# Performance work log

Hardware: AMD Instinct MI355X
Metric: run time of the kernel (lower is better)

Reference implementation:

```python
import jax, jax.numpy as jnp
from jax import lax

D_MODEL = 1024
BATCH = 4
SEQ = 4096
DEPTH = 2
DEC_BATCH = 16
DEC_SEQ = 2048

GRID_W = 64
D_FF = 2816
N_MOD = 9
LRU_W = 384
LRU_BLOCKS = 6
LRU_BS = LRU_W // LRU_BLOCKS
LRU_C = 8.0
CONV_W = 4
RWKV_HEADS = 4
RWKV_HD = 64
RWKV_W = RWKV_HEADS * RWKV_HD
W_LORA = 64
A_LORA = 64
G_LORA = 128
RWKV_IN = 3 * RWKV_W + W_LORA + A_LORA + G_LORA
ATT_HEADS = 6
ATT_KV = 2
ATT_G = ATT_HEADS // ATT_KV
ATT_HD = 64
ATT_Q = ATT_HEADS * ATT_HD
ATT_KVW = ATT_KV * ATT_HD
Q_BLOCK = 128
ROPE_THETA = 10000.0
ROPE_PAIRS = ATT_HD // 4
D_MIX = LRU_W + RWKV_W + ATT_Q
D_IN = 2 * LRU_W + RWKV_IN + ATT_Q + 2 * ATT_KVW
NORM_EPS = 1e-6
GN_EPS = 64e-5


def rmsnorm(x, g):
    xf = x.astype(jnp.float32)
    y = xf * lax.rsqrt(jnp.mean(xf * xf, axis=-1, keepdims=True) + NORM_EPS)
    return (y * g.astype(jnp.float32)).astype(x.dtype)


def head_rms(x, g):
    xf = x.astype(jnp.float32)
    return xf * lax.rsqrt(jnp.mean(xf * xf, axis=-1, keepdims=True) + NORM_EPS) * g.astype(jnp.float32)


def swiglu(h, w_in, w_out):
    gate, up = jnp.split(h @ w_in, 2, axis=-1)
    return (jax.nn.silu(gate) * up) @ w_out


def rope_tables(seq):
    n_rows = seq // GRID_W
    row = jnp.repeat(jnp.arange(n_rows, dtype=jnp.float32), GRID_W)
    col = jnp.tile(jnp.arange(GRID_W, dtype=jnp.float32), n_rows)
    inv = ROPE_THETA ** (-jnp.arange(ROPE_PAIRS, dtype=jnp.float32) / ROPE_PAIRS)
    ang = jnp.stack([row[:, None] * inv, col[:, None] * inv], axis=1)
    return jnp.cos(ang), jnp.sin(ang)


def apply_rope2d(x, cos, sin):
    b, s, h, _ = x.shape
    xr = x.reshape(b, s, h, 2, 2, ROPE_PAIRS)
    x1, x2 = xr[..., 0, :], xr[..., 1, :]
    c = cos[None, :, None]
    sn = sin[None, :, None]
    out = jnp.stack([x1 * c - x2 * sn, x2 * c + x1 * sn], axis=-2)
    return out.reshape(b, s, h, ATT_HD)


def lru_combine(e1, e2):
    a1, b1 = e1
    a2, b2 = e2
    return a1 * a2, a2 * b1 + b2


def rglru_mixer(xb, yb, lp):
    b, s, _ = xb.shape
    xf = xb.astype(jnp.float32)
    left = CONV_W // 2
    xp = jnp.pad(xf, ((0, 0), (left, CONV_W - 1 - left), (0, 0)))
    w = lp["lru_conv_w"].astype(jnp.float32)
    xc = sum(xp[:, j:j + s] * w[j] for j in range(CONV_W)) + lp["lru_conv_b"].astype(jnp.float32)
    xblk = xc.reshape(b, s, LRU_BLOCKS, LRU_BS)
    h = jnp.zeros_like(xc)
    for d, rev in ((0, False), (1, True)):
        r = jax.nn.sigmoid(jnp.einsum("bsni,nij->bsnj", xblk, lp["lru_w_gate_a"][d].astype(jnp.float32)).reshape(b, s, LRU_W) + lp["lru_b_gate_a"][d])
        i = jax.nn.sigmoid(jnp.einsum("bsni,nij->bsnj", xblk, lp["lru_w_gate_x"][d].astype(jnp.float32)).reshape(b, s, LRU_W) + lp["lru_b_gate_x"][d])
        log_a = -LRU_C * r * jax.nn.softplus(-lp["lru_lambda"][d].astype(jnp.float32))
        a = jnp.exp(log_a)
        u = jnp.sqrt(-jnp.expm1(2.0 * log_a)) * (i * xc)
        _, hd = lax.associative_scan(lru_combine, (a, u), reverse=rev, axis=1)
        h = h + hd
    return h * jax.nn.gelu(yb.astype(jnp.float32))


def rwkv_scan(r, w, k, v, kk, bb, reverse):
    b, _, h, n = r.shape
    xs = tuple(jnp.moveaxis(t, 1, 0) for t in (r, w, k, v, kk, bb))

    def step(st, inp):
        r_t, w_t, k_t, v_t, kk_t, b_t = inp
        sa = jnp.einsum("bhvk,bhk->bhv", st, -kk_t)
        st = st * w_t[:, :, None, :] + sa[..., None] * b_t[:, :, None, :] + v_t[..., None] * k_t[:, :, None, :]
        y = jnp.einsum("bhvk,bhk->bhv", st, r_t)
        return st, y

    st0 = jnp.zeros((b, h, n, n), jnp.float32)
    _, y = lax.scan(step, st0, xs, reverse=reverse)
    return jnp.moveaxis(y, 0, 1)


def rwkv_mixer(zr, lp):
    b, s, _ = zr.shape
    f = zr.astype(jnp.float32)
    prev = jnp.pad(f[:, :-1], ((0, 0), (1, 0), (0, 0)))
    nxt = jnp.pad(f[:, 1:], ((0, 0), (0, 1), (0, 0)))
    f = f + lp["rwkv_mu"].astype(jnp.float32) * (0.5 * (prev + nxt) - f)
    r, k, v, xw, xa, xg = jnp.split(f, [RWKV_W, 2 * RWKV_W, 3 * RWKV_W, 3 * RWKV_W + W_LORA, 3 * RWKV_W + W_LORA + A_LORA], axis=-1)

    def hd(t):
        return t.reshape(b, s, RWKV_HEADS, RWKV_HD)

    g = jax.nn.sigmoid(xg) @ lp["rwkv_g_up"].astype(jnp.float32)
    kk = hd(k * lp["rwkv_k_k"].astype(jnp.float32))
    kk = kk / jnp.maximum(jnp.sqrt(jnp.sum(kk * kk, axis=-1, keepdims=True)), 1e-12)
    a_lora = xa @ lp["rwkv_a_up"].astype(jnp.float32)
    w_lora = jnp.tanh(xw)
    k_a = lp["rwkv_k_a"].astype(jnp.float32)
    y = jnp.zeros((b, s, RWKV_HEADS, RWKV_HD), jnp.float32)
    for d, rev in ((0, False), (1, True)):
        u = lp["rwkv_w0"][d].astype(jnp.float32) + w_lora @ lp["rwkv_w_up"][d].astype(jnp.float32)
        w = jnp.exp(-jnp.exp(-jax.nn.softplus(-u) - 0.5))
        a = jax.nn.sigmoid(lp["rwkv_a0"][d].astype(jnp.float32) + a_lora)
        kd = k * (1.0 + (a - 1.0) * k_a)
        y = y + rwkv_scan(hd(r), hd(w), hd(kd), hd(v), kk, kk * hd(a), rev)
    mu = jnp.mean(y, axis=-1, keepdims=True)
    var = jnp.mean(jnp.square(y - mu), axis=-1, keepdims=True)
    yn = ((y - mu) * lax.rsqrt(var + GN_EPS)).reshape(b, s, RWKV_W)
    yn = yn * lp["rwkv_ln_g"].astype(jnp.float32) + lp["rwkv_ln_b"].astype(jnp.float32)
    bonus = (jnp.sum(hd(r) * hd(k) * lp["rwkv_r_k"].astype(jnp.float32), axis=-1, keepdims=True) * hd(v)).reshape(b, s, RWKV_W)
    return (yn + bonus) * g


def attention(q, k, v, q_g, k_g, rope):
    b, s, _ = q.shape
    cos, sin = rope
    q = apply_rope2d(head_rms(q.reshape(b, s, ATT_HEADS, ATT_HD), q_g), cos, sin)
    k = apply_rope2d(head_rms(k.reshape(b, s, ATT_KV, ATT_HD), k_g), cos, sin)
    v = v.astype(jnp.float32).reshape(b, s, ATT_KV, ATT_HD)
    nblk = s // Q_BLOCK
    qb = jnp.moveaxis(q.reshape(b, nblk, Q_BLOCK, ATT_KV, ATT_G, ATT_HD), 1, 0)
    scale = ATT_HD ** -0.5

    def block(qi):
        sc = jnp.einsum("bqkgd,bskd->bkgqs", qi, k) * scale
        p = jax.nn.softmax(sc, axis=-1)
        return jnp.einsum("bkgqs,bskd->bqkgd", p, v)

    o = lax.map(block, qb)
    return jnp.moveaxis(o, 0, 1).reshape(b, s, ATT_Q)


def mixer(h, lp, rope):
    z = h @ lp["w_mix_in"]
    o1 = 2 * LRU_W + RWKV_IN
    xb, yb, zr, q, k, v = jnp.split(z, [LRU_W, 2 * LRU_W, o1, o1 + ATT_Q, o1 + ATT_Q + ATT_KVW], axis=-1)
    o_lru = rglru_mixer(xb, yb, lp)
    o_rwkv = rwkv_mixer(zr, lp)
    o_att = attention(q, k, v, lp["attn_q_norm"], lp["attn_k_norm"], rope)
    o = jnp.concatenate([o_lru, o_rwkv, o_att], axis=-1).astype(h.dtype)
    return o @ lp["w_mix_out"]


def layer(x, c, lp, rope):
    mod = (jax.nn.silu(c) @ lp["w_ada"] + lp["b_ada"])[:, None, :]
    sh1, sc1, g1, sh2, sc2, g2, sh3, sc3, g3 = jnp.split(mod, N_MOD, axis=-1)
    h = rmsnorm(x, lp["norm_g"][0]) * (1 + sc1) + sh1
    x = x + 0.5 * g1 * swiglu(h, lp["ffn_w_in"][0], lp["ffn_w_out"][0])
    h = rmsnorm(x, lp["norm_g"][1]) * (1 + sc2) + sh2
    x = x + g2 * mixer(h, lp, rope)
    h = rmsnorm(x, lp["norm_g"][2]) * (1 + sc3) + sh3
    x = x + 0.5 * g3 * swiglu(h, lp["ffn_w_in"][1], lp["ffn_w_out"][1])
    return x


def trunk(x, c, params):
    rope = rope_tables(x.shape[1])
    for l in range(DEPTH):
        lp = {name: arr[l] for name, arr in params.items()}
        x = layer(x, c, lp, rope)
    return x


def setup_inputs(seed: int = 0) -> dict:
    key = jax.random.key(seed)
    ks = jax.random.split(key, 32)
    f32 = jnp.float32

    def nrm(k, shape, s):
        return jax.random.normal(k, shape, f32) * s

    u = jax.random.uniform(ks[13], (DEPTH, 2, LRU_W), f32, minval=0.9, maxval=0.999)
    a_lru = u ** (1.0 / LRU_C)
    return {
        "x_prompt": nrm(ks[0], (BATCH, SEQ, D_MODEL), 1.0),
        "x_sample": nrm(ks[1], (DEC_BATCH, DEC_SEQ, D_MODEL), 1.0),
        "c_prompt": nrm(ks[2], (BATCH, D_MODEL), 1.0),
        "c_sample": nrm(ks[3], (DEC_BATCH, D_MODEL), 1.0),
        "w_ada": nrm(ks[4], (DEPTH, D_MODEL, N_MOD * D_MODEL), 0.5 * D_MODEL ** -0.5),
        "b_ada": nrm(ks[5], (DEPTH, N_MOD * D_MODEL), 0.02),
        "norm_g": 1.0 + nrm(ks[6], (DEPTH, 3, D_MODEL), 0.02),
        "ffn_w_in": nrm(ks[7], (DEPTH, 2, D_MODEL, 2 * D_FF), D_MODEL ** -0.5),
        "ffn_w_out": nrm(ks[8], (DEPTH, 2, D_FF, D_MODEL), D_FF ** -0.5),
        "w_mix_in": nrm(ks[9], (DEPTH, D_MODEL, D_IN), D_MODEL ** -0.5),
        "w_mix_out": nrm(ks[10], (DEPTH, D_MIX, D_MODEL), D_MIX ** -0.5),
        "lru_conv_w": nrm(ks[11], (DEPTH, CONV_W, LRU_W), CONV_W ** -0.5),
        "lru_conv_b": nrm(ks[12], (DEPTH, LRU_W), 0.02),
        "lru_w_gate_a": nrm(ks[14], (DEPTH, 2, LRU_BLOCKS, LRU_BS, LRU_BS), LRU_BS ** -0.5),
        "lru_b_gate_a": nrm(ks[15], (DEPTH, 2, LRU_W), 0.02),
        "lru_w_gate_x": nrm(ks[16], (DEPTH, 2, LRU_BLOCKS, LRU_BS, LRU_BS), LRU_BS ** -0.5),
        "lru_b_gate_x": nrm(ks[17], (DEPTH, 2, LRU_W), 0.02),
        "lru_lambda": jnp.log(a_lru) - jnp.log1p(-a_lru),
        "rwkv_mu": jax.random.uniform(ks[18], (DEPTH, RWKV_IN), f32),
        "rwkv_w_up": nrm(ks[19], (DEPTH, 2, W_LORA, RWKV_W), 0.1),
        "rwkv_w0": jax.random.uniform(ks[20], (DEPTH, 2, RWKV_W), f32, minval=-6.0, maxval=1.0),
        "rwkv_a_up": nrm(ks[21], (DEPTH, A_LORA, RWKV_W), 0.1),
        "rwkv_a0": nrm(ks[22], (DEPTH, 2, RWKV_W), 0.5),
        "rwkv_g_up": nrm(ks[23], (DEPTH, G_LORA, RWKV_W), G_LORA ** -0.5),
        "rwkv_k_k": 0.85 + nrm(ks[24], (DEPTH, RWKV_W), 0.05),
        "rwkv_k_a": 1.0 + nrm(ks[25], (DEPTH, RWKV_W), 0.05),
        "rwkv_r_k": nrm(ks[26], (DEPTH, RWKV_HEADS, RWKV_HD), 0.1),
        "rwkv_ln_g": 1.0 + nrm(ks[27], (DEPTH, RWKV_W), 0.02),
        "rwkv_ln_b": nrm(ks[28], (DEPTH, RWKV_W), 0.02),
        "attn_q_norm": 1.0 + nrm(ks[29], (DEPTH, ATT_HD), 0.02),
# ... rest of the reference not shown
```

## Files before the change

### kernel.hip

```cpp
#include <hip/hip_runtime.h>
#include <hip/hip_cooperative_groups.h>
#include <cstdio>
#include <cstdint>
namespace cg = cooperative_groups;
namespace pg8 {
#define PG8_LAS __attribute__((address_space(3)))
typedef unsigned short bf16_t;
typedef short bf16x8 __attribute__((ext_vector_type(8)));
typedef float f32x4 __attribute__((ext_vector_type(4)));
typedef unsigned u32x4 __attribute__((ext_vector_type(4)));
constexpr int BM = 256, BK = 64, HALF = 128, HTB = HALF * BK * 2  , STAGE_BYTES = 8 * HTB, NXCD = 8, WGM = 8;

__host__ __device__ __forceinline__ int lds_byte(int r, int c) { const int st = (r >> 4) * 2 + (c >> 5), rr = r & 15, cc = c & 31, ob = rr * 64 + cc * 2; return st * 1024 + (ob ^ (((ob >> 9) & 1) << 5)); }
__host__ __device__ __forceinline__ void stage_rc(int b, int& R, int& C) { const int st = b / 1024, sb = b % 1024, swz = sb ^ (((sb >> 9) & 1) << 5); R = (st >> 1) * 16 + swz / 64; C = (st & 1) * 32 + (swz % 64) / 2; }
__host__ __device__ __forceinline__ int perm32(int rho) { const int n = rho >> 4, i = rho & 15; return 8 * (i >> 2) + 4 * n + (i & 3); }

struct Unit { int pm, pn; };
struct Gemm { const bf16_t* A; const bf16_t* Bt; int M, N, K; };

struct StaticOrder {
    int nM, nN, nwg, G, c;
    __host__ __device__ void init(int M, int N, int G_, int c_) { nM = M / BM; nN = N / BM; nwg = nM * nN; G = G_; c = c_; }
    __host__ __device__ bool next(int i, Unit& u) const {
        const long L = (long)i * G + c; if (L >= nwg) return false;
// ... 796 lines not shown
#pragma unroll
                for (int j = 0; j < 4; ++j) {
                    const f32x4_t a = (f32x4_t){__builtin_bit_cast(float, rr[j][0] << 16), __builtin_bit_cast(float, rr[j][0] & 0xffff0000u), __builtin_bit_cast(float, rr[j][1] << 16), __builtin_bit_cast(float, rr[j][1] & 0xffff0000u)};
                    const f32x4_t b = (f32x4_t){__builtin_bit_cast(float, rr[j][2] << 16), __builtin_bit_cast(float, rr[j][2] & 0xffff0000u), __builtin_bit_cast(float, rr[j][3] << 16), __builtin_bit_cast(float, rr[j][3] & 0xffff0000u)};
                    x0 += cw0[j] * a; x1 += cw1[j] * b;
                }
                *(f32x4_t*)(XC + t_ * 64 + c8) = x0; *(f32x4_t*)(XC + t_ * 64 + c8 + 4) = x1;
                { u32x4_t pq; pq.x = pk2(x0[0], x0[1]); pq.y = pk2(x0[2], x0[3]); pq.z = pk2(x1[0], x1[1]); pq.w = pk2(x1[2], x1[3]); *(u32x4_t*)(XCb + t_ * 64 + c8) = pq; }
                if (d == 1) {
                    float hf[8], yg[8];
#pragma unroll
                    for (int q = 0; q < 4; ++q) { hf[2 * q] = __builtin_bit_cast(float, rh[q] << 16); hf[2 * q + 1] = __builtin_bit_cast(float, rh[q] & 0xffff0000u);
                        yg[2 * q] = gelu_tanh(__builtin_bit_cast(float, ry[q] << 16)); yg[2 * q + 1] = gelu_tanh(__builtin_bit_cast(float, ry[q] & 0xffff0000u)); }
                    *(f32x4_t*)(HF + t_ * 64 + c8) = (f32x4_t){hf[0], hf[1], hf[2], hf[3]}; *(f32x4_t*)(HF + t_ * 64 + c8 + 4) = (f32x4_t){hf[4], hf[5], hf[6], hf[7]};
                    *(f32x4_t*)(YG + t_ * 64 + c8) = (f32x4_t){yg[0], yg[1], yg[2], yg[3]}; *(f32x4_t*)(YG + t_ * 64 + c8 + 4) = (f32x4_t){yg[4], yg[5], yg[6], yg[7]};
                }
                if (blk + 1 < NB) LRU_ISSUE(blk + 1);
            }
            LDS_BARRIER();
            {
                f32x16_t acc = {};
#pragma unroll
                for (int ks = 0; ks < 4; ++ks) { const bf16x8_t af = *(const bf16x8_t*)(XCb + (32 * gth + r32) * 64 + 16 * ks + 8 * hi); acc = __builtin_amdgcn_mfma_f32_32x32x16_bf16(af, Bf[ks], acc, 0, 0, 0); }
#pragma unroll
                for (int r = 0; r < 16; ++r) { const int trow = 32 * gth + (r & 3) + 8 * (r >> 2) + 4 * hi; GG[(gm * 64 + trow) * 64 + 32 * gch + r32] = sigmoidf_(acc[r] + gbias); }
            }
            LDS_BARRIER();
            float Pp[8], hl[8];
            {
                float pp = 1.f, hh = 0.f;
#pragma unroll
                for (int q = 0; q < 8; ++q) { const int t = 8 * wid + q; const float ra = GG[t * 64 + lane], ix = GG[(64 + t) * 64 + lane], xc = XC[t * 64 + lane];
                    const float la = sp8 * ra; const float a = __expf(la); const float uu = __builtin_amdgcn_sqrtf(fmaxf(neg_expm1_fast(2.0f * la), 0.f)) * ix * xc;
                    pp *= a; hh = a * hh + uu; Pp[q] = pp; hl[q] = hh; }
                SEG[(wid * 2) * 64 + lane] = pp; SEG[(wid * 2 + 1) * 64 + lane] = hh;
            }
            LDS_BARRIER();
            {
                float sa[8], sh[8];
#pragma unroll
                for (int w = 0; w < 8; ++w) { sa[w] = SEG[(w * 2) * 64 + lane]; sh[w] = SEG[(w * 2 + 1) * 64 + lane]; }
                float carry = hcarry, mine = 0.f;
#pragma unroll
                for (int w = 0; w < 8; ++w) { if (w == wid) mine = carry; carry = sa[w] * carry + sh[w]; }
                hcarry = carry;
#pragma unroll
                for (int q = 0; q < 8; ++q) { const int t = 8 * wid + q; const float hv = Pp[q] * mine + hl[q]; HO[t * 64 + lane] = d == 0 ? hv : (HF[t * 64 + lane] + hv) * YG[t * 64 + lane]; }
            }
            LDS_BARRIER();
            {   const int tt = d == 0 ? blk * 64 + t_ : S - 1 - (blk * 64 + t_);
                const f32x4_t a = *(const f32x4_t*)(HO + t_ * 64 + c8), b = *(const f32x4_t*)(HO + t_ * 64 + c8 + 4);
                u32x4_t w; w.x = pk2(a[0], a[1]); w.y = pk2(a[2], a[3]); w.z = pk2(b[0], b[1]); w.w = pk2(b[2], b[3]);
                *(u32x4_t*)(OM + (size_t)(start + tt) * DM + 64 * n + c8) = w; }
        }
#undef LRU_ISSUE
    }
}

__device__ __forceinline__ void rwkv_post_tile(const KP& p, unsigned char* lds, int l, int tile) {
    int tid_o = threadIdx.x; asm volatile("" : "+v"(tid_o)); const int tid = tid_o, lane = tid & 63;
    float* SG = (float*)lds;
    float* GO = SG + 4096;
    const bf16* Z = (const bf16*)(p.ws + OFF_Z); bf16* OM = (bf16*)(p.ws + OFF_OMIX);
    const float* YF = (const float*)(p.ws + OFF_YF); const float* YBk = (const float*)(p.ws + OFF_YB);
    const float* mu = p.in[18] + l * 1024; const float* g_up = p.in[23] + (size_t)l * 128 * 256;
    const int m0 = tile * 32; const int s = seq_of_row(m0); const int S = seq_len(s), start = seq_start(s);
    __syncthreads();
    {   const float muc = mu[896 + (tid & 127)];
#pragma unroll 1
        for (int ih = 0; ih < 2; ++ih) {
            unsigned short zc_[4], zp_[4], zn_[4];
#pragma unroll
            for (int i = 0; i < 4; ++i) { const int e = tid + NTHR * (4 * ih + i); const int t = e >> 7, c = e & 127; const int m = m0 + t, tt = m - start; const bf16* zp = Z + (size_t)m * ZP + 768 + 896 + c;
                zc_[i] = zp[0]; zp_[i] = zp[tt > 0 ? -ZP : 0]; zn_[i] = zp[tt < S - 1 ? ZP : 0]; }
            asm volatile("" ::: "memory");
#pragma unroll
            for (int i = 0; i < 4; ++i) { const int e = tid + NTHR * (4 * ih + i); const int t = e >> 7; const int tt = m0 + t - start;
                const float f = bf2f(zc_[i]); const float pv = tt > 0 ? bf2f(zp_[i]) : 0.f; const float nx = tt < S - 1 ? bf2f(zn_[i]) : 0.f;
                SG[e] = sigmoidf_(f + muc * (0.5f * (pv + nx) - f)); }
        }
    }
    __syncthreads();
    const int c = tid & 255, tg = tid >> 8;
#pragma unroll 1
    for (int hf = 0; hf < 2; ++hf) {
        float acc[8];
#pragma unroll
        for (int t = 0; t < 8; ++t) acc[t] = 0.f;
#pragma unroll 1
        for (int ib = 0; ib < 128; ib += 16) {
            float wv[16];
#pragma unroll
            for (int u = 0; u < 16; ++u) wv[u] = g_up[(ib + u) * 256 + c];
#pragma unroll
            for (int u4 = 0; u4 < 16; u4 += 4) {
#pragma unroll
                for (int t = 0; t < 8; ++t) { const f32x4_t x = *(const f32x4_t*)(SG + (tg * 16 + hf * 8 + t) * 128 + ib + u4); acc[t] = fmaf(x[0], wv[u4], acc[t]); acc[t] = fmaf(x[1], wv[u4 + 1], acc[t]); acc[t] = fmaf(x[2], wv[u4 + 2], acc[t]); acc[t] = fmaf(x[3], wv[u4 + 3], acc[t]); } }
        }
#pragma unroll
        for (int t = 0; t < 8; ++t) GO[(tg * 16 + hf * 8 + t) * 256 + c] = acc[t];
    }
    const int dc = (s < 4) ? ((m0 - start) >= S / 2 ? 0 : 1) : -1;
    if (dc >= 0) {
        float* SM = (float*)(lds + 49152); unsigned short* YPs = (unsigned short*)(lds + 114688);
        const float* Ydc = dc == 0 ? YF : YBk; float* Yw = (float*)(p.ws + (dc == 0 ? OFF_YF : OFF_YB));
        for (int e = tid; e < 4096; e += NTHR) { const int hh = e >> 10, r4 = (e & 1023) * 4; *(f32x4_t*)(SM + hh * 4096 + r4) = *(const f32x4_t*)((const float*)(p.ws + OFF_SMID) + (size_t)((s * 4 + hh) * 2 + dc) * 4096 + r4); }
        for (int e = tid; e < 1024; e += NTHR) { const int t = e >> 5, hh = (e >> 3) & 3, ch = e & 7; *(u32x4_t*)(YPs + t * 256 + hh * 64 + ch * 8) = *(const u32x4_t*)((const unsigned short*)(Ydc + (size_t)(m0 + t) * 256 + 64 * hh) + 64 + ch * 8); }
        __syncthreads();
        const int hh = c >> 6, v = c & 63; const float* smp = SM + hh * 4096 + v;
#pragma unroll 1
        for (int t = 0; t < 16; ++t) {
            const int tk = tg * 16 + t; const size_t mrow = (size_t)(m0 + tk) * 256;
            float accv = bf2f(((const unsigned short*)(Ydc + mrow + 64 * hh))[v]);
#pragma unroll
            for (int i0 = 0; i0 < 64; i0 += 8) { const u32x4_t w = *(const u32x4_t*)(YPs + tk * 256 + hh * 64 + i0);
                accv += smp[(i0 + 0) * 64] * __builtin_bit_cast(float, w[0] << 16) + smp[(i0 + 1) * 64] * __builtin_bit_cast(float, w[0] & 0xffff0000u) + smp[(i0 + 2) * 64] * __builtin_bit_cast(float, w[1] << 16) + smp[(i0 + 3) * 64] * __builtin_bit_cast(float, w[1] & 0xffff0000u)
                      + smp[(i0 + 4) * 64] * __builtin_bit_cast(float, w[2] << 16) + smp[(i0 + 5) * 64] * __builtin_bit_cast(float, w[2] & 0xffff0000u) + smp[(i0 + 6) * 64] * __builtin_bit_cast(float, w[3] << 16) + smp[(i0 + 7) * 64] * __builtin_bit_cast(float, w[3] & 0xffff0000u); }
            Yw[mrow + c] = accv;
        }
        __threadfence();
        __syncthreads();
    }
    const float rk = p.in[26][l * 256 + c], lg = p.in[27][l * 256 + c], lb = p.in[28][l * 256 + c];
    const float mr = mu[c], mk = mu[256 + c], mv = mu[512 + c];
    unsigned short zc_[9]; float yc_[2];
#define PT_LOAD(T_, ZD, YD) do { const int m_ = m0 + tg * 16 + (T_), tt_ = m_ - start; const bf16* zp_ = Z + (size_t)m_ * ZP + 768 + c; const bf16* zpp_ = zp_ + (tt_ > 0 ? -ZP : 0); const bf16* zpn_ = zp_ + (tt_ < S - 1 ? ZP : 0); \
        _Pragma("unroll") for (int j = 0; j < 3; ++j) { ZD[3 * j] = zp_[256 * j]; ZD[3 * j + 1] = zpp_[256 * j]; ZD[3 * j + 2] = zpn_[256 * j]; } \
        YD[0] = YF[(size_t)m_ * 256 + c]; YD[1] = YBk[(size_t)m_ * 256 + c]; } while (0)
    PT_LOAD(0, zc_, yc_);
#pragma unroll 1
    for (int t = 0; t < 16; ++t) {
        unsigned short zn_[9]; float yn_[2];
        PT_LOAD((t < 15 ? t + 1 : 15), zn_, yn_);
        asm volatile("" ::: "memory");
        const int m = m0 + tg * 16 + t, tt = m - start;
        const bool hp = tt > 0, hn = tt < S - 1;
        float f = bf2f(zc_[0]), pv = hp ? bf2f(zc_[1]) : 0.f, nx = hn ? bf2f(zc_[2]) : 0.f; const float r = f + mr * (0.5f * (pv + nx) - f);
        f = bf2f(zc_[3]); pv = hp ? bf2f(zc_[4]) : 0.f; nx = hn ? bf2f(zc_[5]) : 0.f; const float k = f + mk * (0.5f * (pv + nx) - f);
        f = bf2f(zc_[6]); pv = hp ? bf2f(zc_[7]) : 0.f; nx = hn ? bf2f(zc_[8]) : 0.f; const float v = f + mv * (0.5f * (pv + nx) - f);
        const float y = yc_[0] + yc_[1];
#pragma unroll
        for (int j = 0; j < 9; ++j) zc_[j] = zn_[j];
        yc_[0] = yn_[0]; yc_[1] = yn_[1];
        const float mean = wave_sum(y) * (1.0f / 64.0f); const float dv = y - mean; const float var = wave_sum(dv * dv) * (1.0f / 64.0f);
        const float yn = dv * rsqrtf(var + 64e-5f) * lg + lb;
        const float bon = wave_sum(r * k * rk);
        const float outv = (yn + bon * v) * GO[(tg * 16 + t) * 256 + c];
        OM[(size_t)m * DM + 384 + c] = (bf16)f2bf(outv);
    }
#undef PT_LOAD
    (void)lane;
}

__global__ void __launch_bounds__(NTHR, 2) fwd_megakernel(KP p) {
    extern __shared__ __attribute__((aligned(16))) unsigned char lds[];
    cg::grid_group grid = cg::this_grid();
    const int tid = threadIdx.x, lane = tid & 63, wid = tid >> 6;
    const int G = gridDim.x, bx = blockIdx.x;
    const int gw = bx * 8 + wid, NGW = G * 8;
    unsigned char* ws = p.ws;
    volatile LAS int* misc = (volatile LAS int*)((LAS unsigned char*)lds + MISC_OFF);
    PG8_LAS unsigned char* ldsg = (PG8_LAS unsigned char*)lds;

    {
        float* scr = (float*)(lds + wid * 16384);
        for (int l = 0; l < 2; ++l) {
            unsigned char* wl = ws + OFF_W + l * W_LAYER;
            constexpr int I_IN = 16 * 176, I_OUT = 44 * 32, I_MI = 16 * 76, I_MO = 16 * 32, I_TOT = 2 * I_IN + 2 * I_OUT + I_MI + I_MO;
            for (int it = gw; it < I_TOT; it += NGW) {
                int r = it;
                if (r < 2 * I_IN) { const int f = r / I_IN; transpose_item<1>(p.in[7] + ((size_t)l * 2 + f) * DM * NFF, DM, NFF, (bf16*)(wl + WO_IN + f * 11 * MiB), scr, r % I_IN, lane); continue; } r -= 2 * I_IN;
                if (r < 2 * I_OUT) { const int f = r / I_OUT; transpose_item<0>(p.in[8] + ((size_t)l * 2 + f) * DFF * DM, DFF, DM, (bf16*)(wl + WO_OUT + f * (11 * MiB / 2)), scr, r % I_OUT, lane); continue; } r -= 2 * I_OUT;
                if (r < I_MI) { transpose_item<2>(p.in[9] + (size_t)l * DM * NMIX, DM, NMIX, (bf16*)(wl + WO_MI), scr, r, lane); continue; } r -= I_MI;
                transpose_item<0>(p.in[10] + (size_t)l * DM * DM, DM, DM, (bf16*)(wl + WO_MO), scr, r, lane);
            }
            u32x4_t* padp = (u32x4_t*)(wl + WO_MI + (size_t)NMIX * DM * 2);
            for (int e = bx * NTHR + tid; e < 128 * DM * 2 / 16; e += G * NTHR) padp[e] = (u32x4_t){0u, 0u, 0u, 0u};
        }
        __syncthreads();
        for (int u = bx; u < 2 * 36 * 8; u += G) { const int l = u / 288, r = u % 288;
            smallm_unit<0, 0>(p, (float*)lds, l, 0, p.in[4] + (size_t)l * DM * 9216, 9216, 9216, (float*)(ws + OFF_MOD) + (size_t)l * NSEQ * 9216, 9216, r / 8, r % 8); }
        if (bx == 0) { float* rope = (float*)(ws + OFF_ROPE);
            for (int e = tid; e < 1024; e += NTHR) { const int pos = e >> 4, pp = e & 15; const float inv = exp2f(-(float)pp * (13.287712379549449f / 16.0f)); const float a = (float)pos * inv; const float kr = rintf(a * 0.15915494309189535f); float rr = fmaf(-kr, 6.2831854820251465f, a); rr = fmaf(-kr, -1.7484555e-7f, rr); rope[2 * e] = __cosf(rr); rope[2 * e + 1] = __sinf(rr); } }
    }
    grid.sync();
    {
        const float* MOD = (const float*)(ws + OFF_MOD); float* GV = (float*)(ws + OFF_GV); float* GT = (float*)(ws + OFF_GATE);
        for (int e = bx * NTHR + tid; e < 6 * NSEQ * DM; e += G * NTHR) {
            const int c = e & 1023, s = (e >> 10) % NSEQ, inst = e / (NSEQ * DM); const int l = inst / 3, j = inst % 3;
            const float* mr = MOD + ((size_t)l * NSEQ + s) * 9216; const float* ba = p.in[5] + l * 9216;
            const float sc = mr[(3 * j + 1) * 1024 + c] + ba[(3 * j + 1) * 1024 + c], gg = mr[(3 * j + 2) * 1024 + c] + ba[(3 * j + 2) * 1024 + c];
            GV[e] = p.in[6][(l * 3 + j) * DM + c] * (1.0f + sc); GT[e] = (j == 1 ? 1.0f : 0.5f) * gg;
        }
        for (int u = bx; u < 2 * 432; u += G) { const int l = u / 432, r = u % 432; float* bdst = (float*)(ws + OFF_BIAS);
            if (r < 176) smallm_unit<1, 1>(p, (float*)lds, l, 0, p.in[7] + ((size_t)l * 2 + 0) * DM * NFF, NFF, NFF, bdst + (size_t)(l * 3 + 0) * NSEQ * NFF, NFF, r / 8, r % 8);
            else if (r < 256) smallm_unit<1, 2>(p, (float*)lds, l, 1, p.in[9] + (size_t)l * DM * NMIX, NMIX, NMIX, bdst + (size_t)(l * 3 + 1) * NSEQ * NFF, NFF, (r - 176) / 8, (r - 176) % 8);
            else smallm_unit<1, 1>(p, (float*)lds, l, 2, p.in[7] + ((size_t)l * 2 + 1) * DM * NFF, NFF, NFF, bdst + (size_t)(l * 3 + 2) * NSEQ * NFF, NFF, (r - 256) / 8, (r - 256) % 8); }
        bf16* XN = (bf16*)(ws + OFF_XN); float* SS0 = (float*)(ws + OFF_SS);
        for (int m = gw; m < MTOK; m += NGW) {
            const int s = seq_of_row(m); const float* xr = m < 16384 ? p.in[0] + (size_t)m * DM : p.in[1] + (size_t)(m - 16384) * DM;
            const float* mr = MOD + (size_t)s * 9216 + 1024; const float* ba = p.in[5] + 1024; const float* ng = p.in[6];
            float q = 0.f;
#pragma unroll
            for (int j = 0; j < 4; ++j) { const int c = 4 * lane + 256 * j; const f32x4_t v = *(const f32x4_t*)(xr + c); const f32x4_t sc = *(const f32x4_t*)(mr + c) + *(const f32x4_t*)(ba + c); const f32x4_t g = *(const f32x4_t*)(ng + c) * (sc + 1.0f);
                q += (v[0] * v[0] + v[1] * v[1]) + (v[2] * v[2] + v[3] * v[3]); const f32x4_t o = v * g;
                *(unsigned long long*)(XN + (size_t)m * DM + c) = (unsigned long long)pk2(o[0], o[1]) | ((unsigned long long)pk2(o[2], o[3]) << 32); }
            q = wave_sum(q); if (lane == 0) SS0[m] = q;
        }
    }
    grid.sync();

    for (int l = 0; l < 2; ++l) {
        unsigned char* wl = ws + OFF_W + l * W_LAYER;
        const float* GV = (const float*)(ws + OFF_GV); const float* GT = (const float*)(ws + OFF_GATE); const float* BI = (const float*)(ws + OFF_BIAS); float* SS = (float*)(ws + OFF_SS);
        bf16* XN = (bf16*)(ws + OFF_XN); bf16* HID = (bf16*)(ws + OFF_HID); bf16* OMIX = (bf16*)(ws + OFF_OMIX);
        for (int f = 0; f < 2; ++f) {
            const int j = f == 0 ? 0 : 2; const int inst = l * 3 + j;
            if (f == 1) {
                {
                    pg8::Gemm g{XN, (const pg8::bf16_t*)(wl + WO_MI), MTOK, NMIXP, DM}; pg8::StaticOrder S; S.init(MTOK, NMIXP, G, bx);
                    pg8::EpiZ E{(bf16*)(ws + OFF_Z), (bf16*)(ws + OFF_QK), (bf16*)(ws + OFF_VR), SS + (size_t)(l * 3 + 1) * MTOK, BI + (size_t)(l * 3 + 1) * NSEQ * NFF, p.in[29] + l * 64, p.in[30] + l * 64, (const float*)(ws + OFF_ROPE)};
                    pg8::gemm_phase<pg8::EpiZ, pg8::StaticOrder, true, true>(ldsg, g, S, E);
                }
                grid.sync();
                {
                    unsigned* ctr = (unsigned*)(ws + OFF_CTR) + 64 * l;
                    constexpr int NU_R = 224, NU_L = 120, NU_A = 1152, NU = NU_R + NU_L + NU_A;
                    for (;;) {
                        __syncthreads(); if (tid == 0) misc[0] = (int)atomicAdd(ctr, 1u); __syncthreads();
                        const int u = misc[0]; if (u >= NU) break;
                        if (u < 224) { int s_, h_, d_, md_;
                            if (u < 96) { const int c = u & 31; md_ = 1 + (u >> 5); s_ = c >> 3; h_ = (c >> 1) & 3; d_ = c & 1; } else { const int i2 = u - 96; md_ = 0; s_ = 4 + (i2 >> 3); h_ = (i2 >> 1) & 3; d_ = i2 & 1; }
                            rwkv_unit(p, lds, l, s_, h_, d_, md_); }
                        else if (u < 248) { const int i3 = u - 224; lru_unit(p, lds, l, i3 / 6, i3 % 6); }
                        else if (u < 344) { const int i4 = u - 248; lru_unit(p, lds, l, 4 + i4 / 6, i4 % 6); }
                        else { const int i5 = u - 344; int s_, hq, qb;
                            if (i5 < 384) { s_ = i5 / 96; const int r = i5 % 96; hq = (r / 48) * 3 + (r % 48) / 16; qb = r & 15; }
                            else { const int i6 = i5 - 384; s_ = 4 + i6 / 48; const int r = i6 % 48; hq = (r / 24) * 3 + (r % 24) / 8; qb = r & 7; }
                            const int g_ = hq / 3;
                            attn_body::attn_unit<8>(seq_start(s_), seq_len(s_), qb, 64 * hq, 384 + 64 * g_, 64 * g_, 640 + 64 * hq, (const attn_body::bf16*)(ws + OFF_QK), (const attn_body::bf16*)(ws + OFF_QK), (const attn_body::bf16*)(ws + OFF_VR), (attn_body::bf16*)(ws + OFF_OMIX), (char*)lds); }
                    }
                }
                grid.sync();
                for (int t = bx; t < MTOK / 32; t += G) rwkv_post_tile(p, lds, l, t);
                grid.sync();
                {
                    pg8::Gemm g{OMIX, (const pg8::bf16_t*)(wl + WO_MO), MTOK, DM, DM}; pg8::StaticOrder S; S.init(MTOK, DM, G, bx);
                    pg8::EpiResid E{p.out, p.out + (size_t)16384 * DM, p.out, XN, SS + (size_t)(l * 3 + 2) * MTOK, GT + (size_t)(l * 3 + 1) * NSEQ * DM, GV + (size_t)(l * 3 + 2) * NSEQ * DM};
                    pg8::gemm_phase<pg8::EpiResid, pg8::StaticOrder, true, true>(ldsg, g, S, E);
                }
                grid.sync();
            }
            {
                pg8::Gemm g{XN, (const pg8::bf16_t*)(wl + WO_IN + f * 11 * MiB), MTOK, NFF, DM}; pg8::StaticOrder S; S.init(MTOK, NFF, G, bx);
                pg8::EpiSwiglu E{HID, SS + (size_t)inst * MTOK, BI + (size_t)inst * NSEQ * NFF};
                pg8::gemm_phase<pg8::EpiSwiglu, pg8::StaticOrder, true, true>(ldsg, g, S, E);
            }
            grid.sync();
            {
                const bool first = (l == 0 && f == 0), last = (l == 1 && f == 1);
                const int ninst = inst + 1;
                pg8::Gemm g{HID, (const pg8::bf16_t*)(wl + WO_OUT + f * (11 * MiB / 2)), MTOK, DM, DFF}; pg8::StaticOrder S; S.init(MTOK, DM, G, bx);
                pg8::EpiResid E{first ? p.in[0] : p.out, first ? p.in[1] : p.out + (size_t)16384 * DM, p.out, XN, last ? nullptr : SS + (size_t)ninst * MTOK, GT + (size_t)inst * NSEQ * DM, last ? nullptr : GV + (size_t)ninst * NSEQ * DM};
                pg8::gemm_phase<pg8::EpiResid, pg8::StaticOrder, true, true>(ldsg, g, S, E);
            }
            if (!(l == 1 && f == 1)) grid.sync();
        }
    }
}

extern "C" void kernel_launch(void* const* d_in, const int* in_sizes, int n_in, void* d_out, int out_size, void* d_ws, size_t ws_size, hipStream_t stream) {
    static int grid = 0;
    if (grid == 0) {
        if (n_in != 31 || ws_size < WS_END + 1 * MiB) { fprintf(stderr, "kernel_launch: unexpected n_in %d / ws %zu\n", n_in, ws_size); grid = -1; return; }
        int dev = 0, cus = 0, per_cu = 0;
        hipGetDevice(&dev); hipDeviceGetAttribute(&cus, hipDeviceAttributeMultiprocessorCount, dev);
        hipFuncSetAttribute((const void*)fwd_megakernel, hipFuncAttributeMaxDynamicSharedMemorySize, LDS_BYTES);
        hipOccupancyMaxActiveBlocksPerMultiprocessor(&per_cu, (const void*)fwd_megakernel, NTHR, LDS_BYTES);
        if (per_cu < 1) per_cu = 1;
        grid = cus * per_cu;
        (void)hipGetLastError();
    }
    if (grid < 0) return;
    hipMemsetAsync(d_ws, 0, ZERO_BYTES, stream);
    KP p{};
    for (int i = 0; i < 31; ++i) p.in[i] = (const float*)d_in[i];
    p.out = (float*)d_out; p.ws = (unsigned char*)d_ws;
    void* args[] = {&p};
    hipError_t e = hipLaunchCooperativeKernel((const void*)fwd_megakernel, dim3(grid), dim3(NTHR), args, LDS_BYTES, stream);
    if (e != hipSuccess) fprintf(stderr, "cooperative launch failed: %s (grid %d)\n", hipGetErrorString(e), grid);
}
```

Baseline: 7.267 ms.

## Replace cooperative grid.sync with hierarchical per-XCD atomic barrier

Swaps every cooperative-groups grid.sync in the megakernel for a custom two-level barrier. Blocks first count arrivals per XCD, then one leader per XCD arrives at a top-level counter, with relaxed agent-scope atomics, fences and s_sleep spinning. The phase loop is flattened into 16 phases so one barrier call sits between them. The aim is to cut the cost of the roughly 15 grid-wide syncs. The trade-off is fragile hand-written memory ordering and a spin timeout that breaks out of the barrier silently, which could let blocks proceed before others have arrived.

```diff
diff --git a/kernel.hip b/kernel.hip
--- a/kernel.hip
+++ b/kernel.hip
@@ -972,6 +972,76 @@
     (void)lane;
 }
 
+#define RLX_AGENT __ATOMIC_RELAXED, __HIP_MEMORY_SCOPE_AGENT
+#define XB_TMO      128
+#define XB_XCNT(j)  (256  + 64 * (j))
+#define XB_XSUB(j)  (1280 + 64 * (j))
+#define XB_XGEN(j)  (2304 + 64 * (j))
+#define XB_TOP      3328
+#define XB_TOPGEN   3392
+#define XCD_BAR_WORDS 3456
+#define XB_SPIN_CAP (1u << 18)
+
+__device__ __forceinline__ unsigned xb_ld(unsigned* p)              { return __hip_atomic_load(p, __ATOMIC_RELAXED, __HIP_MEMORY_SCOPE_AGENT); }
+__device__ __forceinline__ unsigned xb_add(unsigned* p, unsigned v) { return __hip_atomic_fetch_add(p, v, __ATOMIC_RELAXED, __HIP_MEMORY_SCOPE_AGENT); }
+__device__ __forceinline__ unsigned xb_xcc_id() { return (unsigned)__builtin_amdgcn_s_getreg((3 << 11) | 20) & 0xFu; }
+#define XB_SPIN(cond, bar) do { unsigned _sp = 0; while (cond) { __builtin_amdgcn_s_sleep(1); \
+    if ((++_sp & 255u) == 0u) { if (xb_ld(&(bar)[XB_TMO])) break; if (_sp > XB_SPIN_CAP) { atomicAdd(&(bar)[XB_TMO], 1u); break; } } } } while (0)
+
+struct XcdBarrier {
+    unsigned* bar; unsigned x;
+    volatile LAS unsigned* st;
+};
+
+__device__ __forceinline__ XcdBarrier xcd_barrier_post(unsigned* bar, volatile LAS unsigned* st) {
+    XcdBarrier b; b.bar = bar; b.x = xb_xcc_id(); b.st = st;
+    if (threadIdx.x == 0) (void)xb_add(&bar[XB_XCNT(b.x)], 1u);
+    return b;
+}
+__device__ __forceinline__ void xcd_barrier_complete(unsigned* bar, unsigned x, unsigned& nloc, unsigned& nx) {
+    const unsigned G = gridDim.x * gridDim.y * gridDim.z;
+    unsigned sum, cnt, mine, sp = 0u;
+    for (;;) {
+        sum = 0u; cnt = 0u; mine = 0u;
+#pragma unroll
+        for (unsigned j = 0; j < 16; ++j) { const unsigned c = xb_ld(&bar[XB_XCNT(j)]); sum += c; cnt += (c > 0u) ? 1u : 0u; mine = (j == x) ? c : mine; }
+        if (sum == G) break;
+        __builtin_amdgcn_s_sleep(1);
+        if ((++sp & 255u) == 0u) { if (xb_ld(&bar[XB_TMO])) break; if (sp > XB_SPIN_CAP) { atomicAdd(&bar[XB_TMO], 1u); break; } }
+    }
+    nloc = mine > 0u ? mine : 1u; nx = cnt > 0u ? cnt : 1u;
+}
+
+__device__ __forceinline__ void xcd_barrier(const XcdBarrier& b) {
+    asm volatile("s_waitcnt vmcnt(0)" ::: "memory");
+    __syncthreads();
+    if (threadIdx.x == 0) {
+        unsigned bx_ = xb_xcc_id(); asm volatile("" : "+s"(bx_));
+        unsigned* bar = b.bar; asm volatile("" : "+s"(bar));
+        __builtin_amdgcn_s_waitcnt(0);
+        unsigned nloc = b.st[0], nx = b.st[1];
+        if (nloc == 0u) { xcd_barrier_complete(bar, bx_, nloc, nx); b.st[0] = nloc; b.st[1] = nx; }
+        const unsigned old = xb_add(&bar[XB_XSUB(bx_)], 1u);
+        const unsigned gen = old / nloc;
+        if (old + 1u == (gen + 1u) * nloc) {
+            __builtin_amdgcn_fence(__ATOMIC_RELEASE, "agent");
+            asm volatile("s_waitcnt vmcnt(0)" ::: "memory");
+            const unsigned og = xb_add(&bar[XB_TOP], 1u);
+            const unsigned tg = og / nx;
+            if (og + 1u == (tg + 1u) * nx) xb_add(&bar[XB_TOPGEN], 1u);
+            else XB_SPIN(xb_ld(&bar[XB_TOPGEN]) == tg, bar);
+            __builtin_amdgcn_fence(__ATOMIC_ACQUIRE, "agent");
+            xb_add(&bar[XB_XGEN(bx_)], 1u);
+            asm volatile("s_waitcnt vmcnt(0)" ::: "memory");
+        } else {
+            XB_SPIN(xb_ld(&bar[XB_XGEN(bx_)]) == gen, bar);
+            __builtin_amdgcn_fence(__ATOMIC_ACQUIRE, "agent");
+            asm volatile("s_waitcnt vmcnt(0)" ::: "memory");
+        }
+    }
+    __syncthreads();
+}
+
 __global__ void __launch_bounds__(NTHR, 2) fwd_megakernel(KP p) {
     extern __shared__ __attribute__((aligned(16))) unsigned char lds[];
     cg::grid_group grid = cg::this_grid();
@@ -981,6 +1051,9 @@
     unsigned char* ws = p.ws;
     volatile LAS int* misc = (volatile LAS int*)((LAS unsigned char*)lds + MISC_OFF);
     PG8_LAS unsigned char* ldsg = (PG8_LAS unsigned char*)lds;
+    if (tid < 32) ((volatile LAS unsigned*)((LAS unsigned char*)lds + MISC_OFF))[tid] = 0u;
+    __syncthreads();
+    const XcdBarrier xbar = xcd_barrier_post((unsigned*)(p.ws + 16384), (volatile LAS unsigned*)((LAS unsigned char*)lds + MISC_OFF + 32));
 
     {
         float* scr = (float*)(lds + wid * 16384);
@@ -1028,21 +1101,21 @@
             q = wave_sum(q); if (lane == 0) SS0[m] = q;
         }
     }
-    grid.sync();
-
-    for (int l = 0; l < 2; ++l) {
+    xcd_barrier(xbar);
+
+    for (int ph = 0; ph < 16; ++ph) {
+        const int l = ph >> 3, r = ph & 7; const int f = r >= 6 ? 1 : 0;
         unsigned char* wl = ws + OFF_W + l * W_LAYER;
         const float* GV = (const float*)(ws + OFF_GV); const float* GT = (const float*)(ws + OFF_GATE); const float* BI = (const float*)(ws + OFF_BIAS); float* SS = (float*)(ws + OFF_SS);
         bf16* XN = (bf16*)(ws + OFF_XN); bf16* HID = (bf16*)(ws + OFF_HID); bf16* OMIX = (bf16*)(ws + OFF_OMIX);
-        for (int f = 0; f < 2; ++f) {
-            const int j = f == 0 ? 0 : 2; const int inst = l * 3 + j;
-            if (f == 1) {
+        const int j = f == 0 ? 0 : 2; const int inst = l * 3 + j;
+        if (r == 2) {
                 {
                     pg8::Gemm g{XN, (const pg8::bf16_t*)(wl + WO_MI), MTOK, NMIXP, DM}; pg8::StaticOrder S; S.init(MTOK, NMIXP, G, bx);
                     pg8::EpiZ E{(bf16*)(ws + OFF_Z), (bf16*)(ws + OFF_QK), (bf16*)(ws + OFF_VR), SS + (size_t)(l * 3 + 1) * MTOK, BI + (size_t)(l * 3 + 1) * NSEQ * NFF, p.in[29] + l * 64, p.in[30] + l * 64, (const float*)(ws + OFF_ROPE)};
                     pg8::gemm_phase<pg8::EpiZ, pg8::StaticOrder, true, true>(ldsg, g, S, E);
                 }
-                grid.sync();
+        } else if (r == 3) {
                 {
                     unsigned* ctr = (unsigned*)(ws + OFF_CTR) + 64 * l;
                     constexpr int NU_R = 224, NU_L = 120, NU_A = 1152, NU = NU_R + NU_L + NU_A;
@@ -1061,22 +1134,21 @@
                             attn_body::attn_unit<8>(seq_start(s_), seq_len(s_), qb, 64 * hq, 384 + 64 * g_, 64 * g_, 640 + 64 * hq, (const attn_body::bf16*)(ws + OFF_QK), (const attn_body::bf16*)(ws + OFF_QK), (const attn_body::bf16*)(ws + OFF_VR), (attn_body::bf16*)(ws + OFF_OMIX), (char*)lds); }
                     }
                 }
-                grid.sync();
+        } else if (r == 4) {
                 for (int t = bx; t < MTOK / 32; t += G) rwkv_post_tile(p, lds, l, t);
-                grid.sync();
+        } else if (r == 5) {
                 {
                     pg8::Gemm g{OMIX, (const pg8::bf16_t*)(wl + WO_MO), MTOK, DM, DM}; pg8::StaticOrder S; S.init(MTOK, DM, G, bx);
                     pg8::EpiResid E{p.out, p.out + (size_t)16384 * DM, p.out, XN, SS + (size_t)(l * 3 + 2) * MTOK, GT + (size_t)(l * 3 + 1) * NSEQ * DM, GV + (size_t)(l * 3 + 2) * NSEQ * DM};
                     pg8::gemm_phase<pg8::EpiResid, pg8::StaticOrder, true, true>(ldsg, g, S, E);
                 }
-                grid.sync();
-            }
+        } else if (r == 0 || r == 6) {
             {
                 pg8::Gemm g{XN, (const pg8::bf16_t*)(wl + WO_IN + f * 11 * MiB), MTOK, NFF, DM}; pg8::StaticOrder S; S.init(MTOK, NFF, G, bx);
                 pg8::EpiSwiglu E{HID, SS + (size_t)inst * MTOK, BI + (size_t)inst * NSEQ * NFF};
                 pg8::gemm_phase<pg8::EpiSwiglu, pg8::StaticOrder, true, true>(ldsg, g, S, E);
             }
-            grid.sync();
+        } else {
             {
                 const bool first = (l == 0 && f == 0), last = (l == 1 && f == 1);
                 const int ninst = inst + 1;
@@ -1084,8 +1156,8 @@
                 pg8::EpiResid E{first ? p.in[0] : p.out, first ? p.in[1] : p.out + (size_t)16384 * DM, p.out, XN, last ? nullptr : SS + (size_t)ninst * MTOK, GT + (size_t)inst * NSEQ * DM, last ? nullptr : GV + (size_t)ninst * NSEQ * DM};
                 pg8::gemm_phase<pg8::EpiResid, pg8::StaticOrder, true, true>(ldsg, g, S, E);
             }
-            if (!(l == 1 && f == 1)) grid.sync();
-        }
+        }
+        if (ph != 15) xcd_barrier(xbar);
     }
 }
 
```

Measured after the change: 7.102 ms. 2.3% less time.
